# Optimization experiments

Measured on AMD Instinct MI355X. Metric: run time of the kernel, lower is better.

Reference implementation:

```python
"""Hybrid bidirectional encoder block (parallel head groups, Hymba-style).

One trunk layer: RMSNorm -> single combined input projection whose columns are
partitioned between two head groups that read the same normalised input:
  * group A (16 heads x 64): RWKV-7 time mixing (data-dependent decay, vector-valued
    in-context-learning-rate state update), one forward and one backward scan with
    separate decay / ICLR parameters, summed; per-head GroupNorm + bonus term.
  * group B (16 heads x 64): 2-D neighbourhood attention over the token grid
    (row = t // GRID_W, col = t % GRID_W), clamped min(8, ROWS) x 16 windows with keys /
    values gathered per query grid row, learned per-head 2-D relative position bias.
Each group output is multiplied by its own SiLU gate path (part of the combined
projection), the groups are concatenated and sent through one output projection,
added to the residual. Then a Gemma-3n style per-layer input embedding p[i] is
projected to D_MODEL, gated by a sigmoid of the (normalised) residual and added.
A final RMSNorm closes the trunk.

Inputs:  x (BATCH, SEQ, D_MODEL) float32, p (DEPTH, BATCH, SEQ, 256) float32, weights.
Output:  (BATCH, SEQ, D_MODEL).
"""
import math
import jax, jax.numpy as jnp
from jax import lax

D_MODEL = 2048
BATCH = 2
SEQ = 16384
DEPTH = 1

GRID_W = 64
PLE_DIM = 256
MIX_W = D_MODEL
RWKV_W = MIX_W // 2
NAT_W = MIX_W - RWKV_W
HEAD_SIZE = 64
RWKV_HEADS = RWKV_W // HEAD_SIZE
NAT_HEADS = NAT_W // HEAD_SIZE
DECAY_LORA = 64
ICLR_LORA = 64
N_DIR = 2
NAT_KH = 8
NAT_KW = 16
NORM_EPS = 1e-6
LNX_EPS = 64e-5
DECAY_SCALE = math.exp(-0.5)

O_R = 0
O_K = RWKV_W
O_V = 2 * RWKV_W
O_WD = 3 * RWKV_W
O_AD = O_WD + N_DIR * DECAY_LORA
SHIFT_W = O_AD + N_DIR * ICLR_LORA
O_G_RWKV = SHIFT_W
O_NAT = SHIFT_W + RWKV_W
IN_W = O_NAT + 4 * NAT_W


def rms_norm(x, g):
    xf = x.astype(jnp.float32)
    y = xf * lax.rsqrt(jnp.mean(xf * xf, axis=-1, keepdims=True) + NORM_EPS)
    return (y * g.astype(jnp.float32)).astype(x.dtype)


def centred_shift_mix(z, mu_prev, mu_next):
    prev = jnp.pad(z[:, :-1], ((0, 0), (1, 0), (0, 0)))
    nxt = jnp.pad(z[:, 1:], ((0, 0), (0, 1), (0, 0)))
    return z + mu_prev * (prev - z) + mu_next * (nxt - z)


def wkv7_scan(r, w, k, v, a_vec, b_vec, reverse):
    """RWKV-7 recurrence, inputs (B, T, H, N) float32, returns (B, T, H, N).
    S_t = S_{t-1} diag(w_t) + (S_{t-1} a_t) b_t^T + v_t k_t^T ;  y_t = S_t r_t
    """
    bsz, _, nh, n = r.shape
    xs = tuple(jnp.moveaxis(t, 1, 0) for t in (r, w, k, v, a_vec, b_vec))

    def step(state, inp):
        r_t, w_t, k_t, v_t, a_t, b_t = inp
        sa = jnp.einsum('bhvk,bhk->bhv', state, a_t)
        state = (state * w_t[:, :, None, :]
                 + sa[..., None] * b_t[:, :, None, :]
                 + v_t[..., None] * k_t[:, :, None, :])
        y = jnp.einsum('bhvk,bhk->bhv', state, r_t)
        return state, y

    s0 = jnp.zeros((bsz, nh, n, n), jnp.float32)
    _, ys = lax.scan(step, s0, xs, reverse=reverse)
    return jnp.moveaxis(ys, 0, 1)


def rwkv7_branch(zs, gate, w0, w2, a0, a2, k_k, k_a, r_k, lnx_w, lnx_b):
    """zs: (B, T, SHIFT_W) token-shifted projections, gate: (B, T, RWKV_W)."""
    bsz, t_len, _ = zs.shape
    zf = zs.astype(jnp.float32)
    hd = (bsz, t_len, RWKV_HEADS, HEAD_SIZE)
    r = zf[..., O_R:O_K]
    k = zf[..., O_K:O_V]
    v = zf[..., O_V:O_WD]
    wd = zf[..., O_WD:O_AD].reshape(bsz, t_len, N_DIR, DECAY_LORA)
    ad = zf[..., O_AD:SHIFT_W].reshape(bsz, t_len, N_DIR, ICLR_LORA)
    f32 = lambda a: a.astype(jnp.float32)
    decay = jnp.exp(-DECAY_SCALE * jax.nn.sigmoid(
        f32(w0) + jnp.einsum('btdr,drc->btdc', jnp.tanh(wd), f32(w2))))
    iclr = jax.nn.sigmoid(f32(a0) + jnp.einsum('btdr,drc->btdc', ad, f32(a2)))
    kk = (k * f32(k_k)).reshape(hd)
    kk = kk / jnp.maximum(jnp.sqrt(jnp.sum(kk * kk, axis=-1, keepdims=True)), 1e-12)
    k_dir = k[:, :, None, :] * (1.0 + (iclr - 1.0) * f32(k_a))
    rh, vh = r.reshape(hd), v.reshape(hd)
    ys = []
    for d in range(N_DIR):
        ys.append(wkv7_scan(rh, decay[:, :, d].reshape(hd), k_dir[:, :, d].reshape(hd), vh,
                            -kk, kk * iclr[:, :, d].reshape(hd), reverse=(d == 1)))
    y = ys[0] + ys[1]
    mu = jnp.mean(y, axis=-1, keepdims=True)
    var = jnp.mean(jnp.square(y - mu), axis=-1, keepdims=True)
    y = (y - mu) * lax.rsqrt(var + LNX_EPS)
    y = y * f32(lnx_w).reshape(RWKV_HEADS, HEAD_SIZE) + f32(lnx_b).reshape(RWKV_HEADS, HEAD_SIZE)
    bonus = jnp.sum(rh * k.reshape(hd) * f32(r_k), axis=-1, keepdims=True) * vh
    out = (y + bonus).reshape(bsz, t_len, RWKV_W) * jax.nn.silu(gate.astype(jnp.float32))
    return out.astype(zs.dtype)


def nat2d_branch(q, k, v, rpb):
    """2-D neighbourhood attention. q, k, v: (B, T, NAT_W); rpb: (H, 2*NAT_KH-1, 2*NAT_KW-1)."""
    bsz, t_len, _ = q.shape
    rows = t_len // GRID_W
    kh = min(NAT_KH, rows)
    scale = HEAD_SIZE ** -0.5

    def to_grid(a):
        return a.reshape(bsz, rows, GRID_W, NAT_HEADS, HEAD_SIZE).transpose(0, 3, 1, 2, 4)

    qg, kg, vg = to_grid(q), to_grid(k), to_grid(v)
    row_start = jnp.clip(jnp.arange(rows) - kh // 2, 0, rows - kh)
    cols = jnp.arange(GRID_W)
    col_idx = jnp.clip(cols - NAT_KW // 2, 0, GRID_W - NAT_KW)[:, None] + jnp.arange(NAT_KW)[None, :]
    bias_c = col_idx - cols[:, None] + (NAT_KW - 1)

    def one_row(args):
        r, q_row = args
        rs = row_start[r]
        k_rows = lax.dynamic_slice_in_dim(kg, rs, kh, axis=2)
        v_rows = lax.dynamic_slice_in_dim(vg, rs, kh, axis=2)
        k_nb = k_rows[:, :, :, col_idx]
        v_nb = v_rows[:, :, :, col_idx]
        s = jnp.einsum('bhcd,bhicjd->bhcij', q_row, k_nb).astype(jnp.float32) * scale
        bias_r = rs + jnp.arange(kh) - r + (NAT_KH - 1)
        bias = rpb[:, bias_r[None, :, None], bias_c[:, None, :]]
        s = s + bias.astype(jnp.float32)[None]
        prob = jax.nn.softmax(s.reshape(bsz, NAT_HEADS, GRID_W, kh * NAT_KW), axis=-1)
        prob = prob.reshape(bsz, NAT_HEADS, GRID_W, kh, NAT_KW).astype(q.dtype)
        return jnp.einsum('bhcij,bhicjd->bhcd', prob, v_nb)

    out = lax.map(one_row, (jnp.arange(rows), jnp.moveaxis(qg, 2, 0)))
    return out.transpose(1, 0, 3, 2, 4).reshape(bsz, t_len, NAT_W)


def setup_inputs(seed: int = 0) -> dict:
    key = jax.random.key(seed)
    ks = jax.random.split(key, 24)
    nrm = lambda k, s: jax.random.normal(k, s, jnp.float32)
    return {
        "x": nrm(ks[0], (BATCH, SEQ, D_MODEL)),
        "p": nrm(ks[1], (DEPTH, BATCH, SEQ, PLE_DIM)),
        "norm_mix_g": 1.0 + 0.02 * nrm(ks[2], (DEPTH, D_MODEL)),
        "w_in": nrm(ks[3], (DEPTH, D_MODEL, IN_W)) * D_MODEL ** -0.5,
        "shift_mu_prev": jax.random.uniform(ks[4], (DEPTH, SHIFT_W), jnp.float32, 0.0, 0.5),
        "shift_mu_next": jax.random.uniform(ks[5], (DEPTH, SHIFT_W), jnp.float32, 0.0, 0.5),
        "decay_w0": jax.random.uniform(ks[6], (DEPTH, N_DIR, RWKV_W), jnp.float32, -6.0, 1.0),
        "decay_w2": nrm(ks[7], (DEPTH, N_DIR, DECAY_LORA, RWKV_W)) * 0.5 * DECAY_LORA ** -0.5,
        "iclr_a0": 0.5 * nrm(ks[8], (DEPTH, N_DIR, RWKV_W)),
        "iclr_a2": nrm(ks[9], (DEPTH, N_DIR, ICLR_LORA, RWKV_W)) * 0.5 * ICLR_LORA ** -0.5,
        "k_k": 0.85 + 0.05 * nrm(ks[10], (DEPTH, RWKV_W)),
        "k_a": 1.0 + 0.05 * nrm(ks[11], (DEPTH, RWKV_W)),
        "r_k": 0.1 * nrm(ks[12], (DEPTH, RWKV_HEADS, HEAD_SIZE)),
        "lnx_w": 1.0 + 0.02 * nrm(ks[13], (DEPTH, RWKV_W)),
        "lnx_b": 0.02 * nrm(ks[14], (DEPTH, RWKV_W)),
        "nat_rpb": 0.1 * nrm(ks[15], (DEPTH, NAT_HEADS, 2 * NAT_KH - 1, 2 * NAT_KW - 1)),
        "w_out": nrm(ks[16], (DEPTH, MIX_W, D_MODEL)) * MIX_W ** -0.5,
        "ple_norm_g": 1.0 + 0.02 * nrm(ks[17], (DEPTH, D_MODEL)),
        "w_ple_gate": nrm(ks[18], (DEPTH, D_MODEL, D_MODEL)) * D_MODEL ** -0.5,
        "w_ple_proj": nrm(ks[19], (DEPTH, PLE_DIM, D_MODEL)) * PLE_DIM ** -0.5,
        "final_norm_g": 1.0 + 0.02 * nrm(ks[20], (D_MODEL,)),
    }


def reference(x, p, norm_mix_g, w_in, shift_mu_prev, shift_mu_next, decay_w0, decay_w2,
              iclr_a0, iclr_a2, k_k, k_a, r_k, lnx_w, lnx_b, nat_rpb, w_out,
              ple_norm_g, w_ple_gate, w_ple_proj, final_norm_g):
    h = x
    for i in range(DEPTH):
        hn = rms_norm(h, norm_mix_g[i])
        z = hn @ w_in[i]
        zs = centred_shift_mix(z[..., :SHIFT_W], shift_mu_prev[i], shift_mu_next[i])
        y_a = rwkv7_branch(zs, z[..., O_G_RWKV:O_NAT], decay_w0[i], decay_w2[i],
                           iclr_a0[i], iclr_a2[i], k_k[i], k_a[i], r_k[i], lnx_w[i], lnx_b[i])
        qn = z[..., O_NAT:O_NAT + NAT_W]
        kn = z[..., O_NAT + NAT_W:O_NAT + 2 * NAT_W]
        vn = z[..., O_NAT + 2 * NAT_W:O_NAT + 3 * NAT_W]
        gn = z[..., O_NAT + 3 * NAT_W:O_NAT + 4 * NAT_W]
        y_b = nat2d_branch(qn, kn, vn, nat_rpb[i]) * jax.nn.silu(gn)
        h = h + jnp.concatenate([y_a, y_b], axis=-1) @ w_out[i]
        ple_gate = jax.nn.sigmoid(rms_norm(h, ple_norm_g[i]) @ w_ple_gate[i])
        h = h + (p[i] @ w_ple_proj[i]) * ple_gate
    return rms_norm(h, final_norm_g)
```

## Files before the change

### kernel.hip

```cpp
#include <hip/hip_runtime.h>
#include <hip/hip_cooperative_groups.h>
#include <cstdio>
namespace cg = cooperative_groups;

#ifndef MULTI_LAUNCH
#define MULTI_LAUNCH 0
#endif

#define LAS __attribute__((address_space(3)))
typedef unsigned short u16;
typedef short bf16x8 __attribute__((ext_vector_type(8)));
typedef float f32x4 __attribute__((ext_vector_type(4)));
typedef float f32x2 __attribute__((ext_vector_type(2)));
typedef unsigned u32x4 __attribute__((ext_vector_type(4)));
typedef unsigned u32x2 __attribute__((ext_vector_type(2)));
typedef const __attribute__((address_space(4))) f32x2* cf2p;

constexpr int SEQ = 16384, NTOK = 32768, DM = 2048, RW = 1024;
constexpr int NC = 64, LC = SEQ / NC;
constexpr int NTHREADS = 512, LDS_XB = 131072, LDS_BYTES = 131072 + 16;
constexpr float DECAY_SCALE = 0.6065306597126334f;

constexpr size_t MiB = 1ull << 20;
constexpr size_t O_W1T = 0, O_W2T = 33 * MiB, O_W3T = 41 * MiB, O_WPT = 49 * MiB, O_WLT = 50 * MiB;
// ... 165 lines not shown
        if (pn < 13) { base = zs; ld = 3328; colt = pn * 256; }
        else if (pn < 17) { base = zg; ld = 1024; colt = (pn - 13) * 256; }
        else if (pn < 21) { base = qn; ld = 1024; colt = (pn - 17) * 256; }
        else if (pn < 25) { base = kn; ld = 1024; colt = (pn - 21) * 256; }
        else { base = gn; ld = 1024; colt = (pn - 29) * 256; }
        const int col0 = colt + wc * 32 + 8 * fq;
#pragma unroll
        for (int ai = 0; ai < 2; ++ai)
#pragma unroll
            for (int m = 0; m < 4; ++m) { u16* rowp = base + (size_t)(row0 + ai * 128 + m * 16) * ld + col0;
#pragma unroll
                for (int bj = 0; bj < 2; ++bj) { const f32x4 v0 = acc[ai][bj][m][0], v1 = acc[ai][bj][m][1];
                    u32x4 w; w.x = cvt_pk_bf16(v0[0], v0[1]); w.y = cvt_pk_bf16(v0[2], v0[3]); w.z = cvt_pk_bf16(v1[0], v1[1]); w.w = cvt_pk_bf16(v1[2], v1[3]);
                    *(u32x4*)(rowp + bj * 128) = w; } }
    }
};
struct EpiBf {
    static constexpr bool PERM = true;
    u16* O; int ld;
    __device__ __forceinline__ void operator()(const AccT& acc, const Unit& u, int wr, int wc, int fr, int fq) const {
        const int row0 = u.pm * 256 + wr * 64 + fr, col0 = u.pn * 256 + wc * 32 + 8 * fq;
#pragma unroll
        for (int ai = 0; ai < 2; ++ai)
#pragma unroll
            for (int m = 0; m < 4; ++m) { u16* rowp = O + (size_t)(row0 + ai * 128 + m * 16) * ld + col0;
#pragma unroll
                for (int bj = 0; bj < 2; ++bj) { const f32x4 v0 = acc[ai][bj][m][0], v1 = acc[ai][bj][m][1];
                    u32x4 w; w.x = cvt_pk_bf16(v0[0], v0[1]); w.y = cvt_pk_bf16(v0[2], v0[3]); w.z = cvt_pk_bf16(v1[0], v1[1]); w.w = cvt_pk_bf16(v1[2], v1[3]);
                    *(u32x4*)(rowp + bj * 128) = w; } }
    }
};
struct EpiLora {
    static constexpr bool PERM = false;
    const float *w0, *a0, *ka; const float* A; const u16* Kb; float *Wd, *Bd, *KD;
    __device__ __forceinline__ void operator()(const AccT& acc, const Unit& u, int wr, int wc, int fr, int fq) const {
        const int row0 = u.pm * 256 + wr * 64 + fr, col0 = u.pn * 256 + wc * 32 + 4 * fq;
        if (u.pn < 4) {
#pragma unroll
            for (int bj = 0; bj < 2; ++bj)
#pragma unroll
                for (int n = 0; n < 2; ++n) { const int col = col0 + bj * 128 + n * 16; const f32x4 wv = *(const f32x4*)(w0 + col);
#pragma unroll
                    for (int ai = 0; ai < 2; ++ai)
#pragma unroll
                        for (int m = 0; m < 4; ++m) { const int row = row0 + ai * 128 + m * 16; f32x4 o;
#pragma unroll
                            for (int j = 0; j < 4; ++j) o[j] = __expf(-DECAY_SCALE * sigmoidf_(wv[j] + acc[ai][bj][m][n][j]));
                            *(f32x4*)(Wd + (size_t)row * RW + col) = o; asm volatile("" ::: "memory"); } }
        } else {
#pragma unroll
            for (int bj = 0; bj < 2; ++bj)
#pragma unroll
                for (int n = 0; n < 2; ++n) { const int col = col0 - 1024 + bj * 128 + n * 16; const f32x4 av0 = *(const f32x4*)(a0 + col), kav = *(const f32x4*)(ka + col);
#pragma unroll
                    for (int ai = 0; ai < 2; ++ai)
#pragma unroll
                        for (int m = 0; m < 4; ++m) { const int row = row0 + ai * 128 + m * 16; const size_t off = (size_t)row * RW + col;
                            const f32x4 aa = *(const f32x4*)(A + off); const u32x2 kw = *(const u32x2*)(Kb + off);
                            const float kf[4] = {bflo(kw.x), bfhi(kw.x), bflo(kw.y), bfhi(kw.y)}; f32x4 ob, ok;
#pragma unroll
                            for (int j = 0; j < 4; ++j) { const float ic = sigmoidf_(av0[j] + acc[ai][bj][m][n][j]); ob[j] = -aa[j] * ic; ok[j] = kf[j] * (1.0f + (ic - 1.0f) * kav[j]); }
                            *(f32x4*)(Bd + off) = ob; *(f32x4*)(KD + off) = ok; asm volatile("" ::: "memory"); } }
        }
    }
};
struct EpiH {
    static constexpr bool PERM = false;
    const float* X; float* H;
    __device__ __forceinline__ void operator()(const AccT& acc, const Unit& u, int wr, int wc, int fr, int fq) const {
        const int row0 = u.pm * 256 + wr * 64 + fr, col0 = u.pn * 256 + wc * 32 + 4 * fq;
#pragma unroll
        for (int ai = 0; ai < 2; ++ai)
#pragma unroll
            for (int m = 0; m < 4; ++m) { const size_t ro = (size_t)(row0 + ai * 128 + m * 16) * DM + col0;
#pragma unroll
                for (int bj = 0; bj < 2; ++bj)
#pragma unroll
                    for (int n = 0; n < 2; ++n) { const size_t o = ro + bj * 128 + n * 16; *(f32x4*)(H + o) = acc[ai][bj][m][n] + *(const f32x4*)(X + o); } asm volatile("" ::: "memory"); }
    }
};
struct EpiGate {
    static constexpr bool PERM = false;
    float* H; const u16* PP;
    __device__ __forceinline__ void operator()(const AccT& acc, const Unit& u, int wr, int wc, int fr, int fq) const {
        const int row0 = u.pm * 256 + wr * 64 + fr, col0 = u.pn * 256 + wc * 32 + 4 * fq;
#pragma unroll
        for (int ai = 0; ai < 2; ++ai)
#pragma unroll
            for (int m = 0; m < 4; ++m) { const size_t ro = (size_t)(row0 + ai * 128 + m * 16) * DM + col0;
#pragma unroll
                for (int bj = 0; bj < 2; ++bj)
#pragma unroll
                    for (int n = 0; n < 2; ++n) { const size_t o = ro + bj * 128 + n * 16; const f32x4 h = *(const f32x4*)(H + o); const u32x2 pw = *(const u32x2*)(PP + o);
                        const f32x4 a = acc[ai][bj][m][n]; f32x4 r;
                        r[0] = h[0] + bflo(pw.x) * sigmoidf_(a[0]); r[1] = h[1] + bfhi(pw.x) * sigmoidf_(a[1]); r[2] = h[2] + bflo(pw.y) * sigmoidf_(a[2]); r[3] = h[3] + bfhi(pw.y) * sigmoidf_(a[3]);
// ... 144 lines not shown
            float sum = 0.f;
#pragma unroll
            for (int i = 0; i < 8; ++i)
#pragma unroll
                for (int hf = 0; hf < 2; ++hf)
#pragma unroll
                    for (int j = 0; j < 4; ++j) { const float e = __expf(sc[i][hf][j] - mx); sc[i][hf][j] = e; sum += e; }
            sum += __shfl_xor(sum, 16); sum += __shfl_xor(sum, 32);
            const float inv = 1.0f / sum;
            f32x4 o[4];
#pragma unroll
            for (int mt = 0; mt < 4; ++mt) o[mt] = (f32x4){0.f, 0.f, 0.f, 0.f};
#pragma unroll
            for (int i = 0; i < 8; ++i) {
                u32x4 pw; pw.x = cvt_pk_bf16(sc[i][0][0] * inv, sc[i][0][1] * inv); pw.y = cvt_pk_bf16(sc[i][0][2] * inv, sc[i][0][3] * inv);
                pw.z = cvt_pk_bf16(sc[i][1][0] * inv, sc[i][1][1] * inv); pw.w = cvt_pk_bf16(sc[i][1][2] * inv, sc[i][1][3] * inv);
                const bf16x8 bp = __builtin_bit_cast(bf16x8, pw);
#pragma unroll
                for (int mt = 0; mt < 4; ++mt) { const u16* vp = Vb + (size_t)(mt * 16 + l15) * SEQ + i * 64 + cs0 + lq * 8;
                    o[mt] = __builtin_amdgcn_mfma_f32_16x16x32_bf16(*(const bf16x8*)vp, bp, o[mt], 0, 0, 0); }
            }
            const size_t tok = (size_t)(b * SEQ + r * 64 + c);
#pragma unroll
            for (int mt = 0; mt < 4; ++mt) { const int ch = h * 64 + mt * 16 + lq * 4; const u32x2 gw = *(const u32x2*)(Gn + tok * RW + ch);
                const float g0 = bflo(gw.x), g1 = bfhi(gw.x), g2 = bflo(gw.y), g3 = bfhi(gw.y);
                u32x2 w; w.x = cvt_pk_bf16(o[mt][0] * g0 * sigmoidf_(g0), o[mt][1] * g1 * sigmoidf_(g1)); w.y = cvt_pk_bf16(o[mt][2] * g2 * sigmoidf_(g2), o[mt][3] * g3 * sigmoidf_(g3));
                *(u32x2*)(MIX + tok * DM + 1024 + ch) = w; }
        }
    }
}

template <int N> __device__ __forceinline__ void fmac_bc(float& d, float bsrc, float o) { asm volatile("v_fmac_f32_dpp %0, %1, %2 row_newbcast:%3 row_mask:0xf bank_mask:0xf" : "+v"(d) : "v"(bsrc), "v"(o), "n"(N)); }
template <int N> __device__ __forceinline__ float mul_bc(float bsrc, float o) { float d; asm volatile("v_mul_f32_dpp %0, %1, %2 row_newbcast:%3 row_mask:0xf bank_mask:0xf" : "=v"(d) : "v"(bsrc), "v"(o), "n"(N)); return d; }
struct In1 { f32x4 w, a, b, kd; unsigned v; };
struct In2 { f32x4 w, a, b, kd, r; unsigned v; float yo; };
#define BC(x, k) x[(k) & 3]
template <int K> struct ScanK {
    static constexpr int N0 = K >> 2, N1 = (K + 1) >> 2;
    static __device__ __forceinline__ void dot(const float (&S)[64], const f32x4& a, float& s0, float& s1) {
        fmac_bc<N0>(s0, BC(a, K), S[K]); fmac_bc<N1>(s1, BC(a, K + 1), S[K + 1]);
        if constexpr (K + 2 < 64) ScanK<K + 2>::dot(S, a, s0, s1);
    }
    static __device__ __forceinline__ void upd(float (&S)[64], const In2& in, float sa, float vv, float& y0, float& y1) {
        float t0 = mul_bc<N0>(BC(in.kd, K), vv); float t1 = mul_bc<N1>(BC(in.kd, K + 1), vv);
        fmac_bc<N0>(t0, BC(in.w, K), S[K]); fmac_bc<N1>(t1, BC(in.w, K + 1), S[K + 1]);
        fmac_bc<N0>(t0, BC(in.b, K), sa); fmac_bc<N1>(t1, BC(in.b, K + 1), sa);
        S[K] = t0; S[K + 1] = t1;
        fmac_bc<N0>(y0, BC(in.r, K), t0); fmac_bc<N1>(y1, BC(in.r, K + 1), t1);
        if constexpr (K + 2 < 64) ScanK<K + 2>::upd(S, in, sa, vv, y0, y1);
    }
    static __device__ __forceinline__ void updS(float (&S)[64], const In1& in, float sa, float vv) {
        float t0 = mul_bc<N0>(BC(in.kd, K), vv); float t1 = mul_bc<N1>(BC(in.kd, K + 1), vv);
        fmac_bc<N0>(t0, BC(in.w, K), S[K]); fmac_bc<N1>(t1, BC(in.w, K + 1), S[K + 1]);
        fmac_bc<N0>(t0, BC(in.b, K), sa); fmac_bc<N1>(t1, BC(in.b, K + 1), sa);
        S[K] = t0; S[K + 1] = t1;
        if constexpr (K + 2 < 64) ScanK<K + 2>::updS(S, in, sa, vv);
    }
    static __device__ __forceinline__ void updP(float (&P)[64], const In1& in, float sa) {
        float u0 = mul_bc<N0>(BC(in.w, K), P[K]); float u1 = mul_bc<N1>(BC(in.w, K + 1), P[K + 1]);
        fmac_bc<N0>(u0, BC(in.b, K), sa); fmac_bc<N1>(u1, BC(in.b, K + 1), sa);
        P[K] = u0; P[K + 1] = u1;
        if constexpr (K + 2 < 64) ScanK<K + 2>::updP(P, in, sa);
    }
};
__device__ __forceinline__ void scan_pass1(const Params& p, int d) {
    const int lane = threadIdx.x & 63, wid = __builtin_amdgcn_readfirstlane(threadIdx.x >> 6); const unsigned lo16 = (lane & 15) * 16, lo2 = lane * 2;
    const float* Wd = p.out; const float* Bd = p.out + (size_t)NTOK * RW; const float* KD = (const float*)(p.ws + O_KD); const float* A = (const float*)(p.ws + O_A);
    const u16* V = (const u16*)(p.ws + O_V); float* PT = (float*)(p.ws + O_PT); float* SLT = (float*)(p.ws + O_SLT);
    constexpr int NS = 32 * (NC - 1);
    for (int item = blockIdx.x * 8 + wid; item < 2 * NS; item += gridDim.x * 8) {
        const bool isP = item >= NS; const int idx = isP ? item - NS : item;
        const int bh = idx / (NC - 1), c = idx - bh * (NC - 1), b = bh >> 4, h = bh & 15;
        const int t0 = d ? (SEQ - 1 - c * LC) : c * LC;
        const size_t off0 = ((size_t)(b * SEQ + t0)) * RW + h * 64; const long stp = d ? -(long)RW : (long)RW;
        const float *wq = Wd + off0, *aq = A + off0, *bq = Bd + off0, *kq = KD + off0; const u16* vq = V + off0;
        float S[64]; int ln = lane; asm volatile("" : "+v"(ln));
#define SB __builtin_amdgcn_sched_barrier(0)
#define LDX(base, o_) (*(const f32x4*)((const char*)((base) + (o_)) + lo16))
        if (!isP) {
#pragma unroll
            for (int i = 0; i < 64; ++i) S[i] = 0.f;
#define LD1(set, s) { const long o_ = (long)min((int)(s), LC - 1) * stp; set.w = LDX(wq, o_); set.a = LDX(aq, o_); set.b = LDX(bq, o_); set.kd = LDX(kq, o_); set.v = *(const u16*)((const char*)(vq + o_) + lo2); }
#define TOUCH1(set) asm volatile("" :: "v"(set.w), "v"(set.a), "v"(set.b), "v"(set.kd), "v"(set.v))
#define ST1(set) { float s0 = 0.f, s1 = 0.f; ScanK<0>::dot(S, set.a, s0, s1); ScanK<0>::updS(S, set, s0 + s1, __uint_as_float(set.v << 16)); }
            In1 i0, i1; LD1(i0, 0);
#pragma unroll 1
            for (int s = 0; s < LC; s += 2) { TOUCH1(i0); SB; LD1(i1, s + 1); SB; ST1(i0); TOUCH1(i1); SB; LD1(i0, s + 2); SB; ST1(i1); }
#undef LD1
#undef TOUCH1
#undef ST1
        } else {
#pragma unroll
            for (int i = 0; i < 64; ++i) S[i] = (ln == i) ? 1.f : 0.f;
#define LD1(set, s) { const long o_ = (long)min((int)(s), LC - 1) * stp; set.w = LDX(wq, o_); set.a = LDX(aq, o_); set.b = LDX(bq, o_); }
#define TOUCH1(set) asm volatile("" :: "v"(set.w), "v"(set.a), "v"(set.b))
#define ST1(set) { float s0 = 0.f, s1 = 0.f; ScanK<0>::dot(S, set.a, s0, s1); ScanK<0>::updP(S, set, s0 + s1); }
            In1 i0, i1; LD1(i0, 0);
#pragma unroll 1
            for (int s = 0; s < LC; s += 2) { TOUCH1(i0); SB; LD1(i1, s + 1); SB; ST1(i0); TOUCH1(i1); SB; LD1(i0, s + 2); SB; ST1(i1); }
#undef LD1
#undef TOUCH1
#undef ST1
        }
        float* po = (isP ? PT : SLT) + ((size_t)(bh * NC + c)) * 4096 + lane;
#pragma unroll
        for (int i = 0; i < 64; ++i) { *po = S[i]; po += 64; asm volatile("" : "+v"(po)); }
    }
}
__device__ __forceinline__ void scan_combine(const Params& p, float* sl) {
    const int tid = threadIdx.x, vl = tid & 7, k = tid >> 3;
    const float* PT = (const float*)(p.ws + O_PT); const float* SLT = (const float*)(p.ws + O_SLT); float* SIT = (float*)(p.ws + O_SIT);
    for (int item = blockIdx.x; item < 256; item += gridDim.x) {
        const int bh = item >> 3, g = item & 7;
        const float* pt = PT + (size_t)bh * NC * 4096 + k * 64; const float* st = SLT + (size_t)bh * NC * 4096 + k * 64 + g * 8 + vl; float* si = SIT + (size_t)bh * NC * 4096 + k * 64 + g * 8 + vl;
        __syncthreads();
        sl[tid] = 0.f;
        f32x4 Pa[16], Pb[16]; float sla = st[0], slb = 0.f;
#pragma unroll
        for (int i = 0; i < 16; ++i) Pa[i] = *(const f32x4*)(pt + i * 4);
        __syncthreads();
#define CSTEP(Pc, slcur, Pnx, slnx, c) { \
            if ((c) + 1 < NC - 1) { slnx = st[(size_t)((c) + 1) * 4096]; \
                _Pragma("unroll") for (int i = 0; i < 16; ++i) Pnx[i] = *(const f32x4*)(pt + (size_t)((c) + 1) * 4096 + i * 4); } \
            float acc = slcur; \
            _Pragma("unroll") for (int i = 0; i < 16; ++i) { const f32x4 sv = *(const f32x4*)(sl + vl * 64 + i * 4); acc += sv[0] * Pc[i][0] + sv[1] * Pc[i][1] + sv[2] * Pc[i][2] + sv[3] * Pc[i][3]; } \
            __syncthreads(); \
            sl[vl * 64 + k] = acc; si[(size_t)((c) + 1) * 4096] = acc; \
            __syncthreads(); }
#pragma unroll 1
        for (int c = 0; c < NC - 1; c += 2) {
            CSTEP(Pa, sla, Pb, slb, c);
            if (c + 1 < NC - 1) CSTEP(Pb, slb, Pa, sla, c + 1);
        }
#undef CSTEP
    }
}
__device__ __forceinline__ void scan_pass2(const Params& p, int d) {
    const int lane = threadIdx.x & 63, wid = __builtin_amdgcn_readfirstlane(threadIdx.x >> 6); const unsigned lo16 = (lane & 15) * 16, lo2 = lane * 2, lo4b = lane * 4;
    const float* Wd = p.out; const float* Bd = p.out + (size_t)NTOK * RW; const float* KD = (const float*)(p.ws + O_KD); const float* A = (const float*)(p.ws + O_A); const float* R = (const float*)(p.ws + O_R);
    const u16* V = (const u16*)(p.ws + O_V); const float* SIT = (const float*)(p.ws + O_SIT); float* Y = (float*)(p.ws + O_Y);
    for (int item = blockIdx.x * 8 + wid; item < 32 * NC; item += gridDim.x * 8) {
        const int bh = item / NC, c = item - bh * NC, b = bh >> 4, h = bh & 15;
        const int t0 = d ? (SEQ - 1 - c * LC) : c * LC;
        const size_t off0 = ((size_t)(b * SEQ + t0)) * RW + h * 64; const long stp = d ? -(long)RW : (long)RW;
        const float *wq = Wd + off0, *aq = A + off0, *bq = Bd + off0, *kq = KD + off0, *rq = R + off0; const u16* vq = V + off0; float* yq = Y + off0;
        float S[64];
        if (c == 0) {
#pragma unroll
            for (int i = 0; i < 64; ++i) S[i] = 0.f;
        } else { const float* si = SIT + ((size_t)(bh * NC + c)) * 4096 + lane;
#pragma unroll
            for (int i = 0; i < 64; ++i) { S[i] = *si; si += 64; asm volatile("" : "+v"(si)); } }
#define LD2(set, s) { const long o_ = (long)min((int)(s), LC - 1) * stp; set.w = LDX(wq, o_); set.a = LDX(aq, o_); set.b = LDX(bq, o_); set.kd = LDX(kq, o_); \
            set.r = LDX(rq, o_); set.v = *(const u16*)((const char*)(vq + o_) + lo2); set.yo = d ? *(const float*)((const char*)(yq + o_) + lo4b) : 0.f; }
#define ST2(set, s) { float s0 = 0.f, s1 = 0.f; ScanK<0>::dot(S, set.a, s0, s1); float y0 = set.yo, y1 = 0.f; ScanK<0>::upd(S, set, s0 + s1, __uint_as_float(set.v << 16), y0, y1); *(float*)((char*)(yq + (long)(s) * stp) + lo4b) = y0 + y1; }
#define TOUCH2(set) asm volatile("" :: "v"(set.w), "v"(set.a), "v"(set.b), "v"(set.kd), "v"(set.r), "v"(set.v), "v"(set.yo))
        In2 i0, i1; LD2(i0, 0);
#pragma unroll 1
        for (int s = 0; s < LC; s += 2) { TOUCH2(i0); SB; LD2(i1, s + 1); SB; ST2(i0, s); TOUCH2(i1); SB; LD2(i0, s + 2); SB; ST2(i1, s + 1); }
#undef LD2
#undef ST2
    }
}

__device__ __forceinline__ void post_phase(const Params& p) {
    const int lane = threadIdx.x & 63, wid = threadIdx.x >> 6;
    const float* Y = (const float*)(p.ws + O_Y); const u16* V = (const u16*)(p.ws + O_V); const u16* ZG = (const u16*)(p.ws + O_ZG); const float* BON = (const float*)(p.ws + O_BON);
    u16* MIX = (u16*)(p.ws + O_HN); u16* PB = (u16*)(p.ws + O_AL);
    for (int t = blockIdx.x * 8 + wid; t < NTOK; t += gridDim.x * 8) {
        const int c = lane * 16; const size_t o = (size_t)t * RW + c;
        float y[16], v[16], g[16]; float s = 0.f;
#pragma unroll
        for (int j4 = 0; j4 < 4; ++j4) { const f32x4 a = *(const f32x4*)(Y + o + j4 * 4); y[j4 * 4] = a[0]; y[j4 * 4 + 1] = a[1]; y[j4 * 4 + 2] = a[2]; y[j4 * 4 + 3] = a[3]; s += a[0] + a[1] + a[2] + a[3]; }
        ld16bf(V + o, v); ld16bf(ZG + o, g);
        s += __shfl_xor(s, 1); s += __shfl_xor(s, 2); const float mu = s * (1.0f / 64.0f);
        float q = 0.f;
#pragma unroll
        for (int j = 0; j < 16; ++j) { y[j] -= mu; q += y[j] * y[j]; }
        q += __shfl_xor(q, 1); q += __shfl_xor(q, 2); const float rs = rsqrtf(q * (1.0f / 64.0f) + 64e-5f);
        const float bon = BON[(size_t)t * 16 + (lane >> 2)];
        float outv[16];
#pragma unroll
        for (int j4 = 0; j4 < 4; ++j4) { const f32x4 lw = *(const f32x4*)(p.lnx_w + c + j4 * 4), lb = *(const f32x4*)(p.lnx_b + c + j4 * 4);
#pragma unroll
            for (int j = 0; j < 4; ++j) { const int i = j4 * 4 + j; const float yn = y[i] * rs * lw[j] + lb[j]; outv[i] = (yn + bon * v[i]) * g[i] * sigmoidf_(g[i]); } }
        st16bf(MIX + (size_t)t * DM + c, outv);
        { const f32x4 pv = *(const f32x4*)(p.p + (size_t)t * 256 + lane * 4); u32x2 w; w.x = cvt_pk_bf16(pv[0], pv[1]); w.y = cvt_pk_bf16(pv[2], pv[3]); *(u32x2*)(PB + (size_t)t * 256 + lane * 4) = w; }
    }
}
// ... 53 lines not shown
        } else {
            XB_SPIN(xb_ld(&bar[XB_XGEN(b.x)]) == gen, bar);
            __builtin_amdgcn_fence(__ATOMIC_ACQUIRE, "agent");
            asm volatile("s_waitcnt vmcnt(0)" ::: "memory");
        }
    }
    __syncthreads();
}

__global__ void __launch_bounds__(NTHREADS, 2) mega(Params p) {
    extern __shared__ __attribute__((aligned(16))) unsigned char lds[];
    cg::grid_group grid = cg::this_grid();
    unsigned char* ws = p.ws;
    volatile LAS unsigned* xbw = (volatile LAS unsigned*)((LAS unsigned char*)lds + LDS_XB);
    if (threadIdx.x < 4) xbw[threadIdx.x] = 0u;
    __syncthreads();
    const XcdBarrier xbar = xcd_barrier_post((unsigned*)(ws + O_BAR), xbw);
#define PH_ON(n) (p.ph_lo <= (n) && (n) < p.ph_hi)
#define PH_END(n) do { if ((n) + 1 < p.ph_hi) { if ((n) == 0) grid.sync(); else xcd_barrier(xbar); } } while (0)
#ifndef PROBE_PH
#define PROBE_PH -1
#endif
#define RUN(n, ...) if (PH_ON(n)) { __VA_ARGS__ if (PROBE_PH == (n)) { __syncthreads(); __VA_ARGS__ } PH_END(n); }
    RUN(0,
        transpose_cvt(p.w_in, 2048, 8448, (u16*)(ws + O_W1T), 2048, (float*)lds);
        transpose_cvt(p.w_out, 2048, 2048, (u16*)(ws + O_W2T), 2048, (float*)lds);
        transpose_cvt(p.w_ple_gate, 2048, 2048, (u16*)(ws + O_W3T), 2048, (float*)lds);
        transpose_cvt(p.w_ple_proj, 256, 2048, (u16*)(ws + O_WPT), 256, (float*)lds);
        build_wlt(p);
        rownorm<true>(p.x, p.norm_mix_g, ws + O_HN);)
    RUN(1, {
        EpiZ e; e.zs = (u16*)(ws + O_ZS); e.zg = (u16*)(ws + O_ZG); e.qn = (u16*)p.out; e.kn = e.qn + (size_t)NTOK * RW; e.vt = e.kn + (size_t)NTOK * RW; e.gn = e.vt + (size_t)NTOK * RW;
        run_gemm(lds, (const u16*)(ws + O_HN), (const u16*)(ws + O_W1T), NTOK, 8448, 2048, e); })
    RUN(2, nat_phase(p, (float*)lds); if (PROBE_PH == 102) { __syncthreads(); nat_phase(p, (float*)lds); } prep_phase(p);)
#define SCAN_DIR(d, pb) \
    RUN(pb, { \
        EpiLora e; e.w0 = p.decay_w0 + (d) * RW; e.a0 = p.iclr_a0 + (d) * RW; e.ka = p.k_a; e.A = (const float*)(ws + O_A); e.Kb = (const u16*)(ws + O_K); \
        e.Wd = p.out; e.Bd = p.out + (size_t)NTOK * RW; e.KD = (float*)(ws + O_KD); \
        run_gemm(lds, (const u16*)(ws + O_AL), (const u16*)(ws + O_WLT) + (size_t)(d) * 2048 * 256, NTOK, 2048, 256, e); }) \
    RUN(pb + 1, scan_pass1(p, d);) \
    RUN(pb + 2, scan_combine(p, (float*)lds);) \
    RUN(pb + 3, scan_pass2(p, d);)
    SCAN_DIR(0, 3)
    SCAN_DIR(1, 7)
    RUN(11, post_phase(p);)
    RUN(12, {
        EpiH e; e.X = p.x; e.H = p.out;
        run_gemm(lds, (const u16*)(ws + O_HN), (const u16*)(ws + O_W2T), NTOK, 2048, 2048, e);
        EpiBf e2; e2.O = (u16*)(ws + O_R); e2.ld = DM;
        run_gemm(lds, (const u16*)(ws + O_AL), (const u16*)(ws + O_WPT), NTOK, 2048, 256, e2); })
    RUN(13, rownorm<true>(p.out, p.ple_norm_g, ws + O_HN);)
    RUN(14, {
        EpiGate e; e.H = p.out; e.PP = (const u16*)(ws + O_R);
        run_gemm(lds, (const u16*)(ws + O_HN), (const u16*)(ws + O_W3T), NTOK, 2048, 2048, e); })
    RUN(15, rownorm<false>(p.out, p.final_g, p.out);)
}

extern "C" void kernel_launch(void* const* d_in, const int* in_sizes, int n_in, void* d_out, int out_size, void* d_ws, size_t ws_size, hipStream_t stream) {
    static int grid = 0;
    if (grid == 0) {
        if (n_in != 21 || out_size != NTOK * DM || ws_size < WS_END) { fprintf(stderr, "kernel_launch: unexpected shapes (n_in %d out %d ws %zu need %zu)\n", n_in, out_size, ws_size, (size_t)WS_END); grid = -1; return; }
        int dev = 0, cus = 0, per_cu = 0;
        hipGetDevice(&dev); hipDeviceGetAttribute(&cus, hipDeviceAttributeMultiprocessorCount, dev);
        hipFuncSetAttribute((const void*)mega, hipFuncAttributeMaxDynamicSharedMemorySize, LDS_BYTES);
        hipOccupancyMaxActiveBlocksPerMultiprocessor(&per_cu, (const void*)mega, NTHREADS, LDS_BYTES);
        if (per_cu < 1) { fprintf(stderr, "kernel_launch: occupancy query says %d blocks/CU\n", per_cu); grid = -1; return; }
        grid = cus;
    }
    if (grid < 0) return;
    Params p{};
    const float** f = (const float**)&p;
    for (int i = 0; i < 21; ++i) f[i] = (const float*)d_in[i];
    p.out = (float*)d_out; p.ws = (unsigned char*)d_ws;
    hipMemsetAsync((unsigned char*)d_ws + O_BAR, 0, XCD_BAR_WORDS * sizeof(unsigned), stream);
// ... 10 lines not shown
```

Before: 5.463 ms.

## Derive ICLR b/kd terms inside scan, rework combine and state layout

The LoRA epilogue now stores only the sigmoid ICLR value instead of materialising the fp32 b and kd arrays. The scans rebuild b = -a*ic and kd = k*(1+(ic-1)*k_a) in registers from bf16 k, which cuts a full fp32 write plus later re-reads of two large arrays. Chunk state is stored row-contiguous so it can be written and read with vector accesses. scan_combine is rewritten to stage P matrices in double-buffered LDS, use DPP broadcast FMAs and prefetch three chunks ahead. The nat and prep phases are also interleaved across half-blocks, at the cost of extra ALU work inside the scan's critical loop.

```diff
diff --git a/kernel.hip b/kernel.hip
--- a/kernel.hip
+++ b/kernel.hip
@@ -221,7 +221,7 @@
 };
 struct EpiLora {
     static constexpr bool PERM = false;
-    const float *w0, *a0, *ka; const float* A; const u16* Kb; float *Wd, *Bd, *KD;
+    const float *w0, *a0; float *Wd, *IC;
     __device__ __forceinline__ void operator()(const AccT& acc, const Unit& u, int wr, int wc, int fr, int fq) const {
         const int row0 = u.pm * 256 + wr * 64 + fr, col0 = u.pn * 256 + wc * 32 + 4 * fq;
         if (u.pn < 4) {
@@ -240,16 +240,14 @@
 #pragma unroll
             for (int bj = 0; bj < 2; ++bj)
 #pragma unroll
-                for (int n = 0; n < 2; ++n) { const int col = col0 - 1024 + bj * 128 + n * 16; const f32x4 av0 = *(const f32x4*)(a0 + col), kav = *(const f32x4*)(ka + col);
+                for (int n = 0; n < 2; ++n) { const int col = col0 - 1024 + bj * 128 + n * 16; const f32x4 av0 = *(const f32x4*)(a0 + col);
 #pragma unroll
                     for (int ai = 0; ai < 2; ++ai)
 #pragma unroll
-                        for (int m = 0; m < 4; ++m) { const int row = row0 + ai * 128 + m * 16; const size_t off = (size_t)row * RW + col;
-                            const f32x4 aa = *(const f32x4*)(A + off); const u32x2 kw = *(const u32x2*)(Kb + off);
-                            const float kf[4] = {bflo(kw.x), bfhi(kw.x), bflo(kw.y), bfhi(kw.y)}; f32x4 ob, ok;
-#pragma unroll
-                            for (int j = 0; j < 4; ++j) { const float ic = sigmoidf_(av0[j] + acc[ai][bj][m][n][j]); ob[j] = -aa[j] * ic; ok[j] = kf[j] * (1.0f + (ic - 1.0f) * kav[j]); }
-                            *(f32x4*)(Bd + off) = ob; *(f32x4*)(KD + off) = ok; asm volatile("" ::: "memory"); } }
+                        for (int m = 0; m < 4; ++m) { const int row = row0 + ai * 128 + m * 16; f32x4 o;
+#pragma unroll
+                            for (int j = 0; j < 4; ++j) o[j] = sigmoidf_(av0[j] + acc[ai][bj][m][n][j]);
+                            *(f32x4*)(IC + (size_t)row * RW + col) = o; asm volatile("" ::: "memory"); } }
         }
     }
 };
@@ -460,8 +458,10 @@
 
 template <int N> __device__ __forceinline__ void fmac_bc(float& d, float bsrc, float o) { asm volatile("v_fmac_f32_dpp %0, %1, %2 row_newbcast:%3 row_mask:0xf bank_mask:0xf" : "+v"(d) : "v"(bsrc), "v"(o), "n"(N)); }
 template <int N> __device__ __forceinline__ float mul_bc(float bsrc, float o) { float d; asm volatile("v_mul_f32_dpp %0, %1, %2 row_newbcast:%3 row_mask:0xf bank_mask:0xf" : "=v"(d) : "v"(bsrc), "v"(o), "n"(N)); return d; }
-struct In1 { f32x4 w, a, b, kd; unsigned v; };
-struct In2 { f32x4 w, a, b, kd, r; unsigned v; float yo; };
+struct In1 { f32x4 w, a, b, kd; unsigned v; u32x2 kw; };
+struct In2 { f32x4 w, a, b, kd, r; unsigned v; float yo; u32x2 kw; };
+#define DERIVE_B(set) { set.b = -set.a * set.b; asm volatile("" : "+v"(set.b)); }
+#define DERIVE_BK(set) { const f32x4 f_ = set.b * ka4 + c04; set.b = -set.a * set.b; const f32x4 k_ = {bflo(set.kw.x), bfhi(set.kw.x), bflo(set.kw.y), bfhi(set.kw.y)}; set.kd = k_ * f_; asm volatile("" : "+v"(set.b), "+v"(set.kd)); }
 #define BC(x, k) x[(k) & 3]
 template <int K> struct ScanK {
     static constexpr int N0 = K >> 2, N1 = (K + 1) >> 2;
@@ -493,24 +493,25 @@
 };
 __device__ __forceinline__ void scan_pass1(const Params& p, int d) {
     const int lane = threadIdx.x & 63, wid = __builtin_amdgcn_readfirstlane(threadIdx.x >> 6); const unsigned lo16 = (lane & 15) * 16, lo2 = lane * 2;
-    const float* Wd = p.out; const float* Bd = p.out + (size_t)NTOK * RW; const float* KD = (const float*)(p.ws + O_KD); const float* A = (const float*)(p.ws + O_A);
-    const u16* V = (const u16*)(p.ws + O_V); float* PT = (float*)(p.ws + O_PT); float* SLT = (float*)(p.ws + O_SLT);
+    const float* Wd = p.out; const float* Bd = p.out + (size_t)NTOK * RW; const u16* KB = (const u16*)(p.ws + O_K); const float* A = (const float*)(p.ws + O_A);
+    const u16* V = (const u16*)(p.ws + O_V); float* PT = (float*)(p.ws + O_PT); float* SLT = (float*)(p.ws + O_SLT); const unsigned lo8 = (lane & 15) * 8;
     constexpr int NS = 32 * (NC - 1);
     for (int item = blockIdx.x * 8 + wid; item < 2 * NS; item += gridDim.x * 8) {
         const bool isP = item >= NS; const int idx = isP ? item - NS : item;
         const int bh = idx / (NC - 1), c = idx - bh * (NC - 1), b = bh >> 4, h = bh & 15;
         const int t0 = d ? (SEQ - 1 - c * LC) : c * LC;
         const size_t off0 = ((size_t)(b * SEQ + t0)) * RW + h * 64; const long stp = d ? -(long)RW : (long)RW;
-        const float *wq = Wd + off0, *aq = A + off0, *bq = Bd + off0, *kq = KD + off0; const u16* vq = V + off0;
+        const float *wq = Wd + off0, *aq = A + off0, *bq = Bd + off0; const u16* kq = KB + off0; const u16* vq = V + off0;
+        const f32x4 ka4 = *(const f32x4*)(p.k_a + h * 64 + (lane & 15) * 4), c04 = 1.0f - ka4;
         float S[64]; int ln = lane; asm volatile("" : "+v"(ln));
 #define SB __builtin_amdgcn_sched_barrier(0)
 #define LDX(base, o_) (*(const f32x4*)((const char*)((base) + (o_)) + lo16))
         if (!isP) {
 #pragma unroll
             for (int i = 0; i < 64; ++i) S[i] = 0.f;
-#define LD1(set, s) { const long o_ = (long)min((int)(s), LC - 1) * stp; set.w = LDX(wq, o_); set.a = LDX(aq, o_); set.b = LDX(bq, o_); set.kd = LDX(kq, o_); set.v = *(const u16*)((const char*)(vq + o_) + lo2); }
-#define TOUCH1(set) asm volatile("" :: "v"(set.w), "v"(set.a), "v"(set.b), "v"(set.kd), "v"(set.v))
-#define ST1(set) { float s0 = 0.f, s1 = 0.f; ScanK<0>::dot(S, set.a, s0, s1); ScanK<0>::updS(S, set, s0 + s1, __uint_as_float(set.v << 16)); }
+#define LD1(set, s) { const long o_ = (long)min((int)(s), LC - 1) * stp; set.w = LDX(wq, o_); set.a = LDX(aq, o_); set.b = LDX(bq, o_); set.kw = *(const u32x2*)((const char*)(kq + o_) + lo8); set.v = *(const u16*)((const char*)(vq + o_) + lo2); }
+#define TOUCH1(set) asm volatile("" :: "v"(set.w), "v"(set.a), "v"(set.b), "v"(set.kw), "v"(set.v))
+#define ST1(set) { DERIVE_BK(set); float s0 = 0.f, s1 = 0.f; ScanK<0>::dot(S, set.a, s0, s1); ScanK<0>::updS(S, set, s0 + s1, __uint_as_float(set.v << 16)); }
             In1 i0, i1; LD1(i0, 0);
 #pragma unroll 1
             for (int s = 0; s < LC; s += 2) { TOUCH1(i0); SB; LD1(i1, s + 1); SB; ST1(i0); TOUCH1(i1); SB; LD1(i0, s + 2); SB; ST1(i1); }
@@ -522,7 +523,7 @@
             for (int i = 0; i < 64; ++i) S[i] = (ln == i) ? 1.f : 0.f;
 #define LD1(set, s) { const long o_ = (long)min((int)(s), LC - 1) * stp; set.w = LDX(wq, o_); set.a = LDX(aq, o_); set.b = LDX(bq, o_); }
 #define TOUCH1(set) asm volatile("" :: "v"(set.w), "v"(set.a), "v"(set.b))
-#define ST1(set) { float s0 = 0.f, s1 = 0.f; ScanK<0>::dot(S, set.a, s0, s1); ScanK<0>::updP(S, set, s0 + s1); }
+#define ST1(set) { DERIVE_B(set); float s0 = 0.f, s1 = 0.f; ScanK<0>::dot(S, set.a, s0, s1); ScanK<0>::updP(S, set, s0 + s1); }
             In1 i0, i1; LD1(i0, 0);
 #pragma unroll 1
             for (int s = 0; s < LC; s += 2) { TOUCH1(i0); SB; LD1(i1, s + 1); SB; ST1(i0); TOUCH1(i1); SB; LD1(i0, s + 2); SB; ST1(i1); }
@@ -530,59 +531,73 @@
 #undef TOUCH1
 #undef ST1
         }
-        float* po = (isP ? PT : SLT) + ((size_t)(bh * NC + c)) * 4096 + lane;
-#pragma unroll
-        for (int i = 0; i < 64; ++i) { *po = S[i]; po += 64; asm volatile("" : "+v"(po)); }
-    }
-}
-__device__ __forceinline__ void scan_combine(const Params& p, float* sl) {
-    const int tid = threadIdx.x, vl = tid & 7, k = tid >> 3;
+        float* po = (isP ? PT : SLT) + ((size_t)(bh * NC + c)) * 4096 + lane * 64;
+#pragma unroll
+        for (int i = 0; i < 16; ++i) *(f32x4*)(po + 4 * i) = (f32x4){S[4 * i], S[4 * i + 1], S[4 * i + 2], S[4 * i + 3]};
+    }
+}
+template <int J> struct CombJ {
+    static __device__ __forceinline__ void run(const LAS float* pl, float srow, float (&acc)[4]) {
+        const f32x4 q = *(const LAS f32x4*)(pl + J * 64);
+        fmac_bc<J>(acc[0], srow, q[0]); fmac_bc<J>(acc[1], srow, q[1]); fmac_bc<J>(acc[2], srow, q[2]); fmac_bc<J>(acc[3], srow, q[3]);
+        if constexpr (J + 1 < 16) CombJ<J + 1>::run(pl, srow, acc);
+    }
+};
+__device__ __forceinline__ void scan_combine(const Params& p, unsigned char* lds) {
+    const int tid = threadIdx.x, lane = tid & 63, wid = __builtin_amdgcn_readfirstlane(tid >> 6), lq = lane >> 4, k4 = lane & 15;
     const float* PT = (const float*)(p.ws + O_PT); const float* SLT = (const float*)(p.ws + O_SLT); float* SIT = (float*)(p.ws + O_SIT);
+    LAS float* pbuf = (LAS float*)(LAS unsigned char*)lds;
+    LAS float* rowb = pbuf + 8192 + wid * 64;
     for (int item = blockIdx.x; item < 256; item += gridDim.x) {
-        const int bh = item >> 3, g = item & 7;
-        const float* pt = PT + (size_t)bh * NC * 4096 + k * 64; const float* st = SLT + (size_t)bh * NC * 4096 + k * 64 + g * 8 + vl; float* si = SIT + (size_t)bh * NC * 4096 + k * 64 + g * 8 + vl;
+        const int bh = item >> 3, row = (item & 7) * 8 + wid;
+        const float* pt = PT + (size_t)bh * NC * 4096 + tid * 8; const float* st = SLT + (size_t)bh * NC * 4096 + row * 64 + k4 * 4; float* si = SIT + (size_t)bh * NC * 4096 + row * 64 + k4 * 4;
         __syncthreads();
-        sl[tid] = 0.f;
-        f32x4 Pa[16], Pb[16]; float sla = st[0], slb = 0.f;
-#pragma unroll
-        for (int i = 0; i < 16; ++i) Pa[i] = *(const f32x4*)(pt + i * 4);
+        { const f32x4 pa = *(const f32x4*)pt, pb = *(const f32x4*)(pt + 4); *(LAS f32x4*)(pbuf + tid * 8) = pa; *(LAS f32x4*)(pbuf + tid * 8 + 4) = pb; }
+#define PLD(A, B, ci) { const size_t o_ = (size_t)min((int)(ci), NC - 2) * 4096; A = *(const f32x4*)(pt + o_); B = *(const f32x4*)(pt + o_ + 4); }
+#define SLD(Sv, ci) { Sv = *(const f32x4*)(st + (size_t)min((int)(ci), NC - 2) * 4096); }
+        f32x4 pa0, pb0, pa1, pb1, pa2, pb2, sl0, sl1, sl2;
+        PLD(pa0, pb0, 1); PLD(pa1, pb1, 2); PLD(pa2, pb2, 3); SLD(sl0, 0); SLD(sl1, 1); SLD(sl2, 2);
+        float srow = 0.f;
         __syncthreads();
-#define CSTEP(Pc, slcur, Pnx, slnx, c) { \
-            if ((c) + 1 < NC - 1) { slnx = st[(size_t)((c) + 1) * 4096]; \
-                _Pragma("unroll") for (int i = 0; i < 16; ++i) Pnx[i] = *(const f32x4*)(pt + (size_t)((c) + 1) * 4096 + i * 4); } \
-            float acc = slcur; \
-            _Pragma("unroll") for (int i = 0; i < 16; ++i) { const f32x4 sv = *(const f32x4*)(sl + vl * 64 + i * 4); acc += sv[0] * Pc[i][0] + sv[1] * Pc[i][1] + sv[2] * Pc[i][2] + sv[3] * Pc[i][3]; } \
-            __syncthreads(); \
-            sl[vl * 64 + k] = acc; si[(size_t)((c) + 1) * 4096] = acc; \
+#define CSTEP(c, PA, PB, SLV) { \
+            const LAS float* pl = pbuf + ((c) & 1) * 4096 + (lq * 16) * 64 + k4 * 4; \
+            float ac[4] = {0.f, 0.f, 0.f, 0.f}; \
+            CombJ<0>::run(pl, srow, ac); \
+            _Pragma("unroll") for (int q = 0; q < 4; ++q) { ac[q] += __shfl_xor(ac[q], 16); ac[q] += __shfl_xor(ac[q], 32); } \
+            const f32x4 acc = (f32x4){ac[0], ac[1], ac[2], ac[3]} + SLV; \
+            if (lq == 0) { *(LAS f32x4*)(rowb + k4 * 4) = acc; *(f32x4*)(si + (size_t)((c) + 1) * 4096) = acc; } \
+            srow = rowb[lane]; \
+            { LAS float* pn = pbuf + (((c) + 1) & 1) * 4096 + tid * 8; *(LAS f32x4*)pn = PA; *(LAS f32x4*)(pn + 4) = PB; } \
+            PLD(PA, PB, (c) + 4); SLD(SLV, (c) + 3); \
             __syncthreads(); }
 #pragma unroll 1
-        for (int c = 0; c < NC - 1; c += 2) {
-            CSTEP(Pa, sla, Pb, slb, c);
-            if (c + 1 < NC - 1) CSTEP(Pb, slb, Pa, sla, c + 1);
-        }
+        for (int c = 0; c < NC - 1; c += 3) { CSTEP(c, pa0, pb0, sl0); CSTEP(c + 1, pa1, pb1, sl1); CSTEP(c + 2, pa2, pb2, sl2); }
 #undef CSTEP
+#undef PLD
+#undef SLD
     }
 }
 __device__ __forceinline__ void scan_pass2(const Params& p, int d) {
     const int lane = threadIdx.x & 63, wid = __builtin_amdgcn_readfirstlane(threadIdx.x >> 6); const unsigned lo16 = (lane & 15) * 16, lo2 = lane * 2, lo4b = lane * 4;
-    const float* Wd = p.out; const float* Bd = p.out + (size_t)NTOK * RW; const float* KD = (const float*)(p.ws + O_KD); const float* A = (const float*)(p.ws + O_A); const float* R = (const float*)(p.ws + O_R);
+    const float* Wd = p.out; const float* Bd = p.out + (size_t)NTOK * RW; const u16* KB = (const u16*)(p.ws + O_K); const float* A = (const float*)(p.ws + O_A); const float* R = (const float*)(p.ws + O_R); const unsigned lo8 = (lane & 15) * 8;
     const u16* V = (const u16*)(p.ws + O_V); const float* SIT = (const float*)(p.ws + O_SIT); float* Y = (float*)(p.ws + O_Y);
     for (int item = blockIdx.x * 8 + wid; item < 32 * NC; item += gridDim.x * 8) {
         const int bh = item / NC, c = item - bh * NC, b = bh >> 4, h = bh & 15;
         const int t0 = d ? (SEQ - 1 - c * LC) : c * LC;
         const size_t off0 = ((size_t)(b * SEQ + t0)) * RW + h * 64; const long stp = d ? -(long)RW : (long)RW;
-        const float *wq = Wd + off0, *aq = A + off0, *bq = Bd + off0, *kq = KD + off0, *rq = R + off0; const u16* vq = V + off0; float* yq = Y + off0;
+        const float *wq = Wd + off0, *aq = A + off0, *bq = Bd + off0, *rq = R + off0; const u16* kq = KB + off0; const u16* vq = V + off0; float* yq = Y + off0;
+        const f32x4 ka4 = *(const f32x4*)(p.k_a + h * 64 + (lane & 15) * 4), c04 = 1.0f - ka4;
         float S[64];
         if (c == 0) {
 #pragma unroll
             for (int i = 0; i < 64; ++i) S[i] = 0.f;
-        } else { const float* si = SIT + ((size_t)(bh * NC + c)) * 4096 + lane;
-#pragma unroll
-            for (int i = 0; i < 64; ++i) { S[i] = *si; si += 64; asm volatile("" : "+v"(si)); } }
-#define LD2(set, s) { const long o_ = (long)min((int)(s), LC - 1) * stp; set.w = LDX(wq, o_); set.a = LDX(aq, o_); set.b = LDX(bq, o_); set.kd = LDX(kq, o_); \
+        } else { const float* si = SIT + ((size_t)(bh * NC + c)) * 4096 + lane * 64;
+#pragma unroll
+            for (int i = 0; i < 16; ++i) { const f32x4 q = *(const f32x4*)(si + 4 * i); S[4 * i] = q[0]; S[4 * i + 1] = q[1]; S[4 * i + 2] = q[2]; S[4 * i + 3] = q[3]; } }
+#define LD2(set, s) { const long o_ = (long)min((int)(s), LC - 1) * stp; set.w = LDX(wq, o_); set.a = LDX(aq, o_); set.b = LDX(bq, o_); set.kw = *(const u32x2*)((const char*)(kq + o_) + lo8); \
             set.r = LDX(rq, o_); set.v = *(const u16*)((const char*)(vq + o_) + lo2); set.yo = d ? *(const float*)((const char*)(yq + o_) + lo4b) : 0.f; }
-#define ST2(set, s) { float s0 = 0.f, s1 = 0.f; ScanK<0>::dot(S, set.a, s0, s1); float y0 = set.yo, y1 = 0.f; ScanK<0>::upd(S, set, s0 + s1, __uint_as_float(set.v << 16), y0, y1); *(float*)((char*)(yq + (long)(s) * stp) + lo4b) = y0 + y1; }
-#define TOUCH2(set) asm volatile("" :: "v"(set.w), "v"(set.a), "v"(set.b), "v"(set.kd), "v"(set.r), "v"(set.v), "v"(set.yo))
+#define ST2(set, s) { DERIVE_BK(set); float s0 = 0.f, s1 = 0.f; ScanK<0>::dot(S, set.a, s0, s1); float y0 = set.yo, y1 = 0.f; ScanK<0>::upd(S, set, s0 + s1, __uint_as_float(set.v << 16), y0, y1); *(float*)((char*)(yq + (long)(s) * stp) + lo4b) = y0 + y1; }
+#define TOUCH2(set) asm volatile("" :: "v"(set.w), "v"(set.a), "v"(set.b), "v"(set.kw), "v"(set.r), "v"(set.v), "v"(set.yo))
         In2 i0, i1; LD2(i0, 0);
 #pragma unroll 1
         for (int s = 0; s < LC; s += 2) { TOUCH2(i0); SB; LD2(i1, s + 1); SB; ST2(i0, s); TOUCH2(i1); SB; LD2(i0, s + 2); SB; ST2(i1, s + 1); }
@@ -702,14 +717,13 @@
     RUN(1, {
         EpiZ e; e.zs = (u16*)(ws + O_ZS); e.zg = (u16*)(ws + O_ZG); e.qn = (u16*)p.out; e.kn = e.qn + (size_t)NTOK * RW; e.vt = e.kn + (size_t)NTOK * RW; e.gn = e.vt + (size_t)NTOK * RW;
         run_gemm(lds, (const u16*)(ws + O_HN), (const u16*)(ws + O_W1T), NTOK, 8448, 2048, e); })
-    RUN(2, nat_phase(p, (float*)lds); if (PROBE_PH == 102) { __syncthreads(); nat_phase(p, (float*)lds); } prep_phase(p);)
+    RUN(2, if (threadIdx.x < 256) { nat_phase(p, (float*)lds); prep_phase(p); } else { prep_phase(p); nat_phase(p, (float*)lds); })
 #define SCAN_DIR(d, pb) \
     RUN(pb, { \
-        EpiLora e; e.w0 = p.decay_w0 + (d) * RW; e.a0 = p.iclr_a0 + (d) * RW; e.ka = p.k_a; e.A = (const float*)(ws + O_A); e.Kb = (const u16*)(ws + O_K); \
-        e.Wd = p.out; e.Bd = p.out + (size_t)NTOK * RW; e.KD = (float*)(ws + O_KD); \
+        EpiLora e; e.w0 = p.decay_w0 + (d) * RW; e.a0 = p.iclr_a0 + (d) * RW; e.Wd = p.out; e.IC = p.out + (size_t)NTOK * RW; \
         run_gemm(lds, (const u16*)(ws + O_AL), (const u16*)(ws + O_WLT) + (size_t)(d) * 2048 * 256, NTOK, 2048, 256, e); }) \
     RUN(pb + 1, scan_pass1(p, d);) \
-    RUN(pb + 2, scan_combine(p, (float*)lds);) \
+    RUN(pb + 2, scan_combine(p, lds);) \
     RUN(pb + 3, scan_pass2(p, d);)
     SCAN_DIR(0, 3)
     SCAN_DIR(1, 7)
```

After: 5.180 ms. -5.2%, faster.
